# Kernel tuning notes

Measured on AMD Instinct MI355X. Metric: run time of the kernel, lower is better.

## Reference

```python
"""Hybrid bidirectional encoder trunk (DEPTH layers) applied to two request batches that share one set of weights.

Each layer: h = RMSNorm(x). A single combined input projection of h is partitioned into
  mixer A: 2-D neighbourhood attention on the (ROWS, GRID_W) token grid with a learned per-head 2-D relative position bias,
  mixer B: differential attention (two softmax maps, learned lambda, head-wise RMSNorm) with bidirectional ALiBi,
  mixer C: LongNet dilated sliding-window attention, three (window, dilation) head groups combined by softmax denominators, ALiBi,
  one SiLU gate path per mixer (width of that mixer's output) and three per-channel merge gates.
Branch output * SiLU(gate path) is projected to D_MODEL, branches are merged with sigmoid gates, one output projection, residual add.
Final RMSNorm.

Inputs : x_prompt (BATCH, SEQ, D_MODEL), x_sample (DEC_BATCH, DEC_SEQ, D_MODEL), per-layer weights stacked on a leading DEPTH axis.
Outputs: (y_prompt (BATCH, SEQ, D_MODEL), y_sample (DEC_BATCH, DEC_SEQ, D_MODEL)).
"""
import math
import jax, jax.numpy as jnp
from jax import lax
import numpy as np

D_MODEL = 1024
BATCH = 16
SEQ = 2048
DEPTH = 4
DEC_BATCH = 8
DEC_SEQ = 4096

GRID_W = 64
HEAD_DIM = 64
RMS_EPS = 1e-6
NEG_INF = -1e30

NA_HEADS = 8
NA_WIN_ROWS = 8
NA_WIN_COLS = 16
NA_COL_BLOCK = 16
NA_KEY_COLS = NA_COL_BLOCK + NA_WIN_COLS

DIFF_HEADS = 4
DIFF_Q_BLOCK = 128

DIL_PAIRS = ((128, 1), (512, 4), (2048, 16))
DIL_GROUPS = 3
DIL_HEADS = 4
DIL_Q_BLOCK = 64

A_W = NA_HEADS * HEAD_DIM
B_QK = DIFF_HEADS * 2 * HEAD_DIM
B_W = DIFF_HEADS * 2 * HEAD_DIM
C_QKV = DIL_GROUPS * DIL_HEADS * HEAD_DIM
C_W = DIL_HEADS * HEAD_DIM
N_BRANCH = 3
IN_SPLITS = (A_W, A_W, A_W, A_W, B_QK, B_QK, B_W, B_W, C_QKV, C_QKV, C_QKV, C_W, N_BRANCH * D_MODEL)
IN_WIDTH = 4 * A_W + 2 * B_QK + 2 * B_W + 3 * C_QKV + C_W + N_BRANCH * D_MODEL


def rms_norm(x, g):
    xf = x.astype(jnp.float32)
    y = xf * lax.rsqrt(jnp.mean(xf * xf, axis=-1, keepdims=True) + RMS_EPS)
    return (y * g.astype(jnp.float32)).astype(x.dtype)


def alibi_slopes(n):
    return jnp.asarray(2.0 ** (-8.0 * np.arange(1, n + 1) / n), dtype=jnp.float32)


def neighborhood_attention(q, k, v, rpb):
    b, l, h, dh = q.shape
    rows = l // GRID_W
    kh = min(NA_WIN_ROWS, rows)
    n_cb = GRID_W // NA_COL_BLOCK
    qcol = np.arange(GRID_W).reshape(n_cb, NA_COL_BLOCK)
    qstart = np.clip(qcol - NA_WIN_COLS // 2, 0, GRID_W - NA_WIN_COLS)
    kstart = np.clip(np.arange(n_cb) * NA_COL_BLOCK - NA_WIN_COLS // 2, 0, GRID_W - NA_KEY_COLS)
    kcol = kstart[:, None] + np.arange(NA_KEY_COLS)
    col_ok = (kcol[:, None, :] >= qstart[:, :, None]) & (kcol[:, None, :] < qstart[:, :, None] + NA_WIN_COLS)
    col_idx = np.clip(kcol[:, None, :] - qcol[:, :, None] + NA_WIN_COLS - 1, 0, 2 * NA_WIN_COLS - 2)
    mask = jnp.asarray(np.broadcast_to(col_ok[:, None, :, None, :], (n_cb, 1, NA_COL_BLOCK, kh, NA_KEY_COLS)).reshape(n_cb, 1, NA_COL_BLOCK, kh * NA_KEY_COLS))
    row_start = np.clip(np.arange(rows) - kh // 2, 0, rows - kh).astype(np.int32)
    qg = (q * dh ** -0.5).reshape(b, rows, n_cb, NA_COL_BLOCK, h, dh)
    kg = k.reshape(b, rows, GRID_W, h, dh)
    vg = v.reshape(b, rows, GRID_W, h, dh)
    rpb32 = rpb.astype(jnp.float32)

    def one_row(args):
        r, rs = args

        def gather_keys(x):
            x = lax.dynamic_slice_in_dim(x, rs, kh, axis=1)[:, :, kcol]
            return jnp.moveaxis(x, 1, 2).reshape(b, n_cb, kh * NA_KEY_COLS, h, dh)

        kb = gather_keys(kg)
        vb = gather_keys(vg)
        qr = lax.dynamic_index_in_dim(qg, r, axis=1, keepdims=False)
        s = jnp.einsum('bcqhe,bckhe->bchqk', qr, kb).astype(jnp.float32)
        row_off = rs + jnp.arange(kh, dtype=jnp.int32) - r
        bias = rpb32[:, row_off + NA_WIN_ROWS - 1][:, :, col_idx]
        bias = jnp.transpose(bias, (2, 0, 3, 1, 4)).reshape(n_cb, h, NA_COL_BLOCK, kh * NA_KEY_COLS)
        p = jax.nn.softmax(jnp.where(mask, s + bias, NEG_INF), axis=-1).astype(v.dtype)
        return jnp.einsum('bchqk,bckhe->bcqhe', p, vb)

    out = lax.map(one_row, (jnp.arange(rows, dtype=jnp.int32), jnp.asarray(row_start)))
    return jnp.moveaxis(out, 0, 1).reshape(b, l, h * dh)


def diff_attention(q, k, v, lam, slopes, g_diff, lam_init):
    b, l, h, _, dh = q.shape
    nq = l // DIFF_Q_BLOCK
    qb = jnp.moveaxis((q * dh ** -0.5).reshape(b, nq, DIFF_Q_BLOCK, h, 2, dh), 1, 0)
    kpos = jnp.arange(l, dtype=jnp.int32)

    def one_block(args):
        i, qi = args
        s = jnp.einsum('bqhme,bkhme->bhmqk', qi, k).astype(jnp.float32)
        qpos = i * DIFF_Q_BLOCK + jnp.arange(DIFF_Q_BLOCK, dtype=jnp.int32)
        dist = jnp.abs(qpos[:, None] - kpos[None, :]).astype(jnp.float32)
        a = jax.nn.softmax(s - slopes[None, :, None, None, None] * dist, axis=-1)
        w = (a[:, :, 0] - lam * a[:, :, 1]).astype(v.dtype)
        return jnp.einsum('bhqk,bkhe->bqhe', w, v)

    o = lax.map(one_block, (jnp.arange(nq, dtype=jnp.int32), qb))
    o = jnp.moveaxis(o, 0, 1).reshape(b, l, h, 2 * dh)
    o = rms_norm(o, g_diff) * (1.0 - lam_init)
    return o.reshape(b, l, h * 2 * dh)


def dilated_group_attention(q, k, v, window, dilation, slopes):
    b, l, h, dh = q.shape
    n = window // (2 * dilation)
    m = l // dilation
    nb = -(-m // DIL_Q_BLOCK)
    mp = nb * DIL_Q_BLOCK
    span = DIL_Q_BLOCK + 2 * n

    def to_classes(x):
        return jnp.moveaxis(x.reshape(b, m, dilation, h, dh), 2, 1)

    qc = jnp.pad(to_classes(q * dh ** -0.5), ((0, 0), (0, 0), (0, mp - m), (0, 0), (0, 0)))
    qc = qc.reshape(b, dilation, nb, DIL_Q_BLOCK, h, dh)
    pad_k = ((0, 0), (0, 0), (n, mp - m + n), (0, 0), (0, 0))
    idx = np.arange(nb)[:, None] * DIL_Q_BLOCK + np.arange(span)[None, :]
    kb = jnp.pad(to_classes(k), pad_k)[:, :, idx]
    vb = jnp.pad(to_classes(v), pad_k)[:, :, idx]
    s = jnp.einsum('bdnqhe,bdnkhe->bdnhqk', qc, kb).astype(jnp.float32)
    rel = (np.arange(span)[None, :] - n) - np.arange(DIL_Q_BLOCK)[:, None]
    mk = idx - n
    ok = (np.abs(rel)[None] <= n) & (mk[:, None, :] >= 0) & (mk[:, None, :] < m)
    bias = -slopes[:, None, None] * jnp.asarray(dilation * np.abs(rel), dtype=jnp.float32)
    s = jnp.where(jnp.asarray(ok)[None, None, :, None], s + bias[None, None, None], NEG_INF)
    lse = jax.nn.logsumexp(s, axis=-1)
    p = jnp.exp(s - lse[..., None]).astype(v.dtype)
    o = jnp.einsum('bdnhqk,bdnkhe->bdnqhe', p, vb).reshape(b, dilation, mp, h, dh)[:, :, :m]
    o = jnp.moveaxis(o, 1, 2).reshape(b, l, h, dh)
    lse = jnp.moveaxis(lse, -1, -2).reshape(b, dilation, mp, h)[:, :, :m]
    lse = jnp.moveaxis(lse, 1, 2).reshape(b, l, h)
    return o, lse


def dilated_attention(q, k, v, slopes):
    b, l, _, dh = q.shape
    outs, lses = [], []
    for g, (window, dilation) in enumerate(DIL_PAIRS):
        sl = slice(g * DIL_HEADS, (g + 1) * DIL_HEADS)
        o, lse = dilated_group_attention(q[:, :, sl], k[:, :, sl], v[:, :, sl], window, dilation, slopes[sl])
        outs.append(o)
        lses.append(lse)
    wts = jax.nn.softmax(jnp.stack(lses, axis=0), axis=0)
    o = jnp.sum(wts[..., None] * jnp.stack(outs, axis=0).astype(jnp.float32), axis=0)
    return o.astype(q.dtype).reshape(b, l, DIL_HEADS * dh)


def encoder_layer(x, lam_init, g_norm, w_in, b_gate, rpb, lam_qk, g_diff, w_br_a, w_br_b, w_br_c, w_out):
    b, t, _ = x.shape
    h = rms_norm(x, g_norm)
    u = h @ w_in
    offs = [int(o) for o in np.cumsum(IN_SPLITS)[:-1]]
    qa, ka, va, za, qb, kb, vb, zb, qc, kc, vc, zc, gl = jnp.split(u, offs, axis=-1)
    ya = neighborhood_attention(qa.reshape(b, t, NA_HEADS, HEAD_DIM), ka.reshape(b, t, NA_HEADS, HEAD_DIM),
                                va.reshape(b, t, NA_HEADS, HEAD_DIM), rpb)
    lq = lam_qk.astype(jnp.float32)
    lam = jnp.exp(jnp.sum(lq[0] * lq[1])) - jnp.exp(jnp.sum(lq[2] * lq[3])) + lam_init
    yb = diff_attention(qb.reshape(b, t, DIFF_HEADS, 2, HEAD_DIM), kb.reshape(b, t, DIFF_HEADS, 2, HEAD_DIM),
                        vb.reshape(b, t, DIFF_HEADS, 2 * HEAD_DIM), lam, alibi_slopes(DIFF_HEADS), g_diff, lam_init)
    nh_c = DIL_GROUPS * DIL_HEADS
    yc = dilated_attention(qc.reshape(b, t, nh_c, HEAD_DIM), kc.reshape(b, t, nh_c, HEAD_DIM),
                           vc.reshape(b, t, nh_c, HEAD_DIM), alibi_slopes(nh_c))
    pa = (ya * jax.nn.silu(za)) @ w_br_a
    pb = (yb * jax.nn.silu(zb)) @ w_br_b
    pc = (yc * jax.nn.silu(zc)) @ w_br_c
    gates = jax.nn.sigmoid((gl.reshape(b, t, N_BRANCH, D_MODEL) + b_gate).astype(jnp.float32)).astype(x.dtype)
    merged = gates[:, :, 0] * pa + gates[:, :, 1] * pb + gates[:, :, 2] * pc
    return x + merged @ w_out


def trunk(x, g_norm, w_in, b_gate, rpb, lam_qk, g_diff, w_br_a, w_br_b, w_br_c, w_out, g_final):
    for l in range(DEPTH):
        lam_init = 0.8 - 0.6 * math.exp(-0.3 * l)
        x = encoder_layer(x, lam_init, g_norm[l], w_in[l], b_gate[l], rpb[l], lam_qk[l], g_diff[l],
                          w_br_a[l], w_br_b[l], w_br_c[l], w_out[l])
    return rms_norm(x, g_final)


def setup_inputs(seed: int = 0) -> dict:
    key = jax.random.key(seed)
    ks = jax.random.split(key, 13)
    f32 = jnp.float32
    nrm = lambda k_, shape: jax.random.normal(k_, shape, dtype=f32)
    return {
        'x_prompt': nrm(ks[0], (BATCH, SEQ, D_MODEL)),
        'x_sample': nrm(ks[1], (DEC_BATCH, DEC_SEQ, D_MODEL)),
        'g_norm': 1.0 + 0.05 * nrm(ks[2], (DEPTH, D_MODEL)),
        'w_in': nrm(ks[3], (DEPTH, D_MODEL, IN_WIDTH)) * D_MODEL ** -0.5,
        'b_gate': 0.1 * nrm(ks[4], (DEPTH, N_BRANCH, D_MODEL)),
        'rpb': 0.1 * nrm(ks[5], (DEPTH, NA_HEADS, 2 * NA_WIN_ROWS - 1, 2 * NA_WIN_COLS - 1)),
        'lam_qk': 0.1 * nrm(ks[6], (DEPTH, 4, HEAD_DIM)),
        'g_diff': 1.0 + 0.05 * nrm(ks[7], (DEPTH, 2 * HEAD_DIM)),
        'w_br_a': nrm(ks[8], (DEPTH, A_W, D_MODEL)) * A_W ** -0.5,
        'w_br_b': nrm(ks[9], (DEPTH, B_W, D_MODEL)) * B_W ** -0.5,
        'w_br_c': nrm(ks[10], (DEPTH, C_W, D_MODEL)) * C_W ** -0.5,
        'w_out': nrm(ks[11], (DEPTH, D_MODEL, D_MODEL)) * D_MODEL ** -0.5,
        'g_final': 1.0 + 0.05 * nrm(ks[12], (D_MODEL,)),
    }


def reference(x_prompt, x_sample, g_norm, w_in, b_gate, rpb, lam_qk, g_diff, w_br_a, w_br_b, w_br_c, w_out, g_final):
    y_prompt = trunk(x_prompt, g_norm, w_in, b_gate, rpb, lam_qk, g_diff, w_br_a, w_br_b, w_br_c, w_out, g_final)
    y_sample = trunk(x_sample, g_norm, w_in, b_gate, rpb, lam_qk, g_diff, w_br_a, w_br_b, w_br_c, w_out, g_final)
    return (y_prompt, y_sample)
```

## Files before the change

kernel.hip:

```cpp
#include <hip/hip_runtime.h>
#include <hip/hip_cooperative_groups.h>
#include <cstdio>
namespace cg = cooperative_groups;
#ifndef PROBE_B
#define PROBE_B 1
#endif
#ifndef PROBE_AC
#define PROBE_AC 1
#endif
#ifndef PROBE_P1
#define PROBE_P1 1
#endif
#ifndef PROBE_3A
#define PROBE_3A 1
#endif
#ifndef PROBE_SMALL
#define PROBE_SMALL 1
#endif
#ifndef PROBE_3B
#define PROBE_3B 1
#endif
#ifndef PROBE_ATT
#define PROBE_ATT 1
#endif
// ... 518 lines not shown
  for (int dt = 0; dt < 4; ++dt) {
    o[dt] = mfma32(*(const LAS bf16x8*)(vb + rd + dt * 32 * TB_ROW + (sub * 2) * 32), pk0, o[dt]);
    o[dt] = mfma32(*(const LAS bf16x8*)(vb + rd + dt * 32 * TB_ROW + (sub * 2 + 1) * 32), pk1, o[dt]);
  }
}

__device__ __forceinline__ void attn_b_pass(const Params& p, int L, int seq, int h, int mp, int qblk, int tq, int tid, float slope2, LAS unsigned char* lds, f32x16 (&o)[4], float& linv) {
  const int lane = tid & 63, q = lane & 31, half = lane >> 5;
  const size_t tokbase = (size_t)seq * L;
  bf16x8 qf[4];
  { const bf16_t* qp = p.u + (tokbase + tq) * UW + U_QB + h * 128 + mp * 64 + half * 8;
#pragma unroll
    for (int ks = 0; ks < 4; ++ks) qf[ks] = ld16(qp + ks * 16); }
  const int spart = tid & 7, srow = tid >> 3;
  const bf16_t* kg = p.u + (tokbase + srow) * UW + U_KB + h * 128 + mp * 64 + spart * 8;
  const bf16_t* vg = p.vt + ((size_t)seq * VW + V_B + h * 128 + srow) * L + spart * 8;
  const int kst = srow * TB_ROW + spart * 16;
  const int vst = srow * TB_ROW + ((spart >> 1) * 16 + (spart & 1) * 4) * 2;
  const int rd = q * TB_ROW + half * 16;
#pragma unroll
  for (int dt = 0; dt < 4; ++dt) o[dt] = zero16();
  float mrun = -1e30f, lrun = 0.f;
  f32x16 bp;
#pragma unroll
  for (int i = 0; i < 16; ++i) bp[i] = slope2 * (float)((i >> 2) * 8 + (i & 3));
  const int ntile = L >> 6, t0 = qblk * 4, nR = ntile - t0;
  auto tile_of = [&](int idx) { return idx < nR ? t0 + idx : (t0 - 1) - (idx - nR); };
  bf16x8 krA, vrA0, vrA1, krB, vrB0, vrB1;
  auto gload = [&](int idx, bf16x8& kr, bf16x8& v0, bf16x8& v1) { const int kn = tile_of(idx) * 64; kr = ld16(kg + (size_t)kn * UW); v0 = ld16(vg + kn); v1 = ld16(vg + (size_t)64 * L + kn); };
  auto lwrite = [&](int buf, const bf16x8& kr, const bf16x8& v0, const bf16x8& v1) {
    LAS unsigned char* kb = lds + LDS_K + buf * KB_BYTES; LAS unsigned char* vb = lds + LDS_V + buf * VB_BYTES;
    *(LAS bf16x8*)(kb + kst) = kr;
    *(LAS bf16x4*)(vb + vst) = __builtin_shufflevector(v0, v0, 0, 1, 2, 3); *(LAS bf16x4*)(vb + vst + 16) = __builtin_shufflevector(v0, v0, 4, 5, 6, 7);
    *(LAS bf16x4*)(vb + vst + 64 * TB_ROW) = __builtin_shufflevector(v1, v1, 0, 1, 2, 3); *(LAS bf16x4*)(vb + vst + 64 * TB_ROW + 16) = __builtin_shufflevector(v1, v1, 4, 5, 6, 7);
  };
  auto compute = [&](int idx, int buf) {
    const int k0 = tile_of(idx) * 64;
    const LAS unsigned char* kb = lds + LDS_K + buf * KB_BYTES;
    const LAS unsigned char* vb = lds + LDS_V + buf * VB_BYTES;
    if (idx < 4) {
#pragma unroll
      for (int sub = 0; sub < 2; ++sub) {
        f32x16 sc = zero16();
#pragma unroll
        for (int ks = 0; ks < 4; ++ks) sc = mfma32(*(const LAS bf16x8*)(kb + rd + sub * 32 * TB_ROW + ks * 32), qf[ks], sc);
        const float d0 = (float)(k0 + sub * 32 + half * 4 - tq);
#pragma unroll
        for (int i = 0; i < 16; ++i) sc[i] -= slope2 * fabsf(d0 + (float)((i >> 2) * 8 + (i & 3)));
        float al; bf16x8 pk[2];
        softmax_tile(sc, mrun, lrun, al, pk[0], pk[1]);
        if (__builtin_amdgcn_ballot_w64(al != 1.0f) != 0) {
#pragma unroll
          for (int dt = 0; dt < 4; ++dt) o[dt] *= al;
        }
#pragma unroll
        for (int dt = 0; dt < 4; ++dt)
#pragma unroll
          for (int s2 = 0; s2 < 2; ++s2) o[dt] = mfma32(*(const LAS bf16x8*)(vb + rd + dt * 32 * TB_ROW + (sub * 2 + s2) * 32), pk[s2], o[dt]);
      }
    } else if (idx < nR) {
#pragma unroll
      for (int sub = 0; sub < 2; ++sub) b_far_subtile<1>(kb, vb, rd, sub, qf, bp, slope2, (float)(k0 + sub * 32 + half * 4 - tq), mrun, lrun, o);
    } else {
#pragma unroll
      for (int sub = 0; sub < 2; ++sub) b_far_subtile<-1>(kb, vb, rd, sub, qf, bp, slope2, (float)(k0 + sub * 32 + half * 4 - tq), mrun, lrun, o);
    }
  };
  gload(0, krA, vrA0, vrA1);
  gload(1, krB, vrB0, vrB1);
  lwrite(0, krA, vrA0, vrA1);
  asm volatile("" : "+v"(qf[0]), "+v"(qf[1]), "+v"(qf[2]), "+v"(qf[3]));
  asm volatile("" : "+v"(krB), "+v"(vrB0), "+v"(vrB1));
  __syncthreads();
#pragma unroll 1
  for (int idx = 0; idx < ntile; idx += 2) {
    if (idx + 2 < ntile) gload(idx + 2, krA, vrA0, vrA1);
    compute(idx, 0);
    lwrite(1, krB, vrB0, vrB1);
    __syncthreads();
    if (idx + 3 < ntile) gload(idx + 3, krB, vrB0, vrB1);
    compute(idx + 1, 1);
    if (idx + 2 < ntile) lwrite(0, krA, vrA0, vrA1);
    __syncthreads();
  }
  linv = frcp(lrun + __shfl_xor(lrun, 32));
}
__device__ void attn_b_block(const Params& p, int layer, int L, int seq, int h, int qblk, LAS unsigned char* lds) {
  const int tid = opaque_tid(), lane = tid & 63, wid = __builtin_amdgcn_readfirstlane(tid >> 6);
  const int q = lane & 31, half = lane >> 5;
  const size_t tokbase = (size_t)seq * L;
  const int tq = qblk * 256 + wid * 32 + q;
  const float slope2 = exp2f(-2.0f * (float)(h + 1)) * LOG2E;
  f32x16 o0[4]; float li0, li1;
  LAS u32x4* park = (LAS u32x4*)(lds + LDS_ATT_END) + wid * 512 + lane;
  attn_b_pass(p, L, seq, h, 0, qblk, tq, tid, slope2, lds, o0, li0);
#pragma unroll
  for (int dt = 0; dt < 4; ++dt)
#pragma unroll
    for (int g2 = 0; g2 < 2; ++g2) {
      u32x4 pk;
#pragma unroll
      for (int k = 0; k < 4; ++k) pk[k] = cvt_pk_bf16(o0[dt][g2 * 8 + 2 * k] * li0, o0[dt][g2 * 8 + 2 * k + 1] * li0);
      park[(dt * 2 + g2) * 64] = pk;
    }
  attn_b_pass(p, L, seq, h, 1, qblk, tq, tid, slope2, lds, o0, li1);
  const float c1 = p.lam[layer] * li1;
  const int tid2 = opaque_tid(), half2 = (tid2 >> 5) & 1;
  const size_t tok2 = (size_t)seq * L + qblk * 256 + (tid2 >> 6) * 32 + (tid2 & 31);
  float ss = 0.f;
#pragma unroll
  for (int dt = 0; dt < 4; ++dt)
#pragma unroll
    for (int g2 = 0; g2 < 2; ++g2) {
      const u32x4 pk = park[(dt * 2 + g2) * 64];
#pragma unroll
      for (int k = 0; k < 4; ++k) {
        const float va = bf_lo(pk[k]) - o0[dt][g2 * 8 + 2 * k] * c1, vb = bf_hi(pk[k]) - o0[dt][g2 * 8 + 2 * k + 1] * c1;
        o0[dt][g2 * 8 + 2 * k] = va; o0[dt][g2 * 8 + 2 * k + 1] = vb; ss += va * va + vb * vb;
      }
    }
  ss += __shfl_xor(ss, 32);
  const float rn = rsqrtf(ss * (1.0f / 128.0f) + 1e-6f) * p.lam[4 + layer];
  const float* gd = p.g_diff + layer * 128;
  bf16_t* yrow = p.yg + tok2 * YW + 512 + h * 128;
  const bf16_t* zrow = p.u + tok2 * UW + U_ZB + h * 128;
#pragma unroll
  for (int dt = 0; dt < 4; ++dt)
#pragma unroll
    for (int g4 = 0; g4 < 4; ++g4) {
      const int dim = dt * 32 + g4 * 8 + half2 * 4;
      const u32x2 zr = *(const u32x2*)(zrow + dim);
      const f32x4 gv = *(const f32x4*)(gd + dim);
      const float y0 = o0[dt][g4 * 4 + 0] * rn * gv[0] * silu(bf_lo(zr[0]));
      const float y1 = o0[dt][g4 * 4 + 1] * rn * gv[1] * silu(bf_hi(zr[0]));
      const float y2 = o0[dt][g4 * 4 + 2] * rn * gv[2] * silu(bf_lo(zr[1]));
      const float y3 = o0[dt][g4 * 4 + 3] * rn * gv[3] * silu(bf_hi(zr[1]));
      u32x2 pk = {cvt_pk_bf16(y0, y1), cvt_pk_bf16(y2, y3)};
      *(u32x2*)(yrow + dim) = pk;
    }
}

constexpr int LDS_AK = 0, LDS_AV = LDS_AK + 2 * KB_BYTES, LDS_ATAB = LDS_AV + 2 * KB_BYTES, ATAB_ROW = 128;
__device__ void attn_a_block(const Params& p, int layer, int L, int seq, int h, int r0, LAS unsigned char* lds) {
  const int tid = opaque_tid(), lane = tid & 63, wid = __builtin_amdgcn_readfirstlane(tid >> 6);
  const int q = lane & 31, half = lane >> 5;
  const size_t tokbase = (size_t)seq * L;
  const int rows = L >> 6;
  const int r = r0 + (wid >> 1), cb2 = wid & 1;
  int rs = r - 4; rs = rs < 0 ? 0 : (rs > rows - 8 ? rows - 8 : rs);
  int kr_lo = r0 - 4; kr_lo = kr_lo < 0 ? 0 : (kr_lo > rows - 8 ? rows - 8 : kr_lo);
  int kr_hi = r0 - 1; kr_hi = (kr_hi < 0 ? 0 : (kr_hi > rows - 8 ? rows - 8 : kr_hi)) + 7;
  const int qcol = cb2 * 32 + q, tq = r * 64 + qcol;
  int qstart = qcol - 8; qstart = qstart < 0 ? 0 : (qstart > 48 ? 48 : qstart);
  bf16x8 qf[4];
  { const bf16_t* qp = p.u + (tokbase + tq) * UW + U_QA + h * 64 + half * 8;
#pragma unroll
    for (int ks = 0; ks < 4; ++ks) qf[ks] = ld16(qp + ks * 16); }
  {
    LAS float* tab = (LAS float*)(lds + LDS_ATAB);
    const float* rpb = p.rpb + ((size_t)layer * 8 + h) * 15 * 31;
    for (int idx = tid; idx < 15 * ATAB_ROW; idx += 512) { const int row = idx >> 7, cc = (idx & 127) - 48; tab[idx] = (cc >= 0 && cc <= 30) ? rpb[row * 31 + cc] * LOG2E : 0.f; }
  }
  const int spart = tid & 7, srow = tid >> 3;
  const bf16_t* kg = p.u + (tokbase + srow) * UW + U_KA + h * 64 + spart * 8;
  const bf16_t* vg = p.vt + ((size_t)seq * VW + V_A + h * 64 + srow) * L + spart * 8;
  const int kst = srow * TB_ROW + spart * 16;
  const int vst = srow * TB_ROW + ((spart >> 1) * 16 + (spart & 1) * 4) * 2;
  const int rd = q * TB_ROW + half * 16;
  f32x16 o[2] = {zero16(), zero16()};
  float mrun = -1e30f, lrun = 0.f;
  bf16x8 kr_, vr_;
  kr_ = ld16(kg + (size_t)(kr_lo * 64) * UW); vr_ = ld16(vg + kr_lo * 64);
  *(LAS bf16x8*)(lds + LDS_AK + kst) = kr_;
  *(LAS bf16x4*)(lds + LDS_AV + vst) = __builtin_shufflevector(vr_, vr_, 0, 1, 2, 3); *(LAS bf16x4*)(lds + LDS_AV + vst + 16) = __builtin_shufflevector(vr_, vr_, 4, 5, 6, 7);
  asm volatile("" : "+v"(qf[0]), "+v"(qf[1]), "+v"(qf[2]), "+v"(qf[3]));
  __syncthreads();
#pragma unroll 1
  for (int kr = kr_lo; kr <= kr_hi; ++kr) {
    const int it = kr - kr_lo;
    const bool more = (kr < kr_hi);
    if (more) { kr_ = ld16(kg + (size_t)((kr + 1) * 64) * UW); vr_ = ld16(vg + (kr + 1) * 64); }
    const LAS unsigned char* kb = lds + LDS_AK + (it & 1) * KB_BYTES;
    const LAS unsigned char* vb = lds + LDS_AV + (it & 1) * KB_BYTES;
    if (kr >= rs && kr < rs + 8) {
      const LAS float* trow = (const LAS float*)(lds + LDS_ATAB) + (kr - r + 7) * ATAB_ROW + (half * 4 - qcol + 15 + 48);
#pragma unroll
      for (int seg = 0; seg < 2; ++seg) {
        f32x16 sc = zero16();
#pragma unroll
        for (int ks = 0; ks < 4; ++ks) sc = mfma32(*(const LAS bf16x8*)(kb + rd + seg * 32 * TB_ROW + ks * 32), qf[ks], sc);
#pragma unroll
        for (int ii = 0; ii < 16; ++ii) {
          const int kcol = seg * 32 + (ii >> 2) * 8 + half * 4 + (ii & 3);
          const bool ok = (kcol >= qstart) && (kcol < qstart + 16);
          sc[ii] = ok ? sc[ii] + trow[seg * 32 + (ii >> 2) * 8 + (ii & 3)] : -INFINITY;
        }
        float al; bf16x8 pk[2];
        softmax_tile(sc, mrun, lrun, al, pk[0], pk[1]);
        if (__builtin_amdgcn_ballot_w64(al != 1.0f) != 0) { o[0] *= al; o[1] *= al; }
#pragma unroll
        for (int dt = 0; dt < 2; ++dt)
#pragma unroll
          for (int s2 = 0; s2 < 2; ++s2) o[dt] = mfma32(*(const LAS bf16x8*)(vb + rd + dt * 32 * TB_ROW + (seg * 2 + s2) * 32), pk[s2], o[dt]);
      }
    }
    if (more) {
      LAS unsigned char* kbn = lds + LDS_AK + ((it + 1) & 1) * KB_BYTES; LAS unsigned char* vbn = lds + LDS_AV + ((it + 1) & 1) * KB_BYTES;
      *(LAS bf16x8*)(kbn + kst) = kr_;
      *(LAS bf16x4*)(vbn + vst) = __builtin_shufflevector(vr_, vr_, 0, 1, 2, 3); *(LAS bf16x4*)(vbn + vst + 16) = __builtin_shufflevector(vr_, vr_, 4, 5, 6, 7);
    }
    __syncthreads();
  }
  const float c = frcp(lrun + __shfl_xor(lrun, 32));
  bf16_t* yrow = p.yg + (tokbase + tq) * YW + h * 64;
  const bf16_t* zrow = p.u + (tokbase + tq) * UW + U_ZA + h * 64;
#pragma unroll
  for (int dt = 0; dt < 2; ++dt)
#pragma unroll
    for (int g4 = 0; g4 < 4; ++g4) {
      const int dim = dt * 32 + g4 * 8 + half * 4;
      const u32x2 zr = *(const u32x2*)(zrow + dim);
      const float y0 = o[dt][g4 * 4 + 0] * c * silu(bf_lo(zr[0]));
      const float y1 = o[dt][g4 * 4 + 1] * c * silu(bf_hi(zr[0]));
      const float y2 = o[dt][g4 * 4 + 2] * c * silu(bf_lo(zr[1]));
      const float y3 = o[dt][g4 * 4 + 3] * c * silu(bf_hi(zr[1]));
      u32x2 pk = {cvt_pk_bf16(y0, y1), cvt_pk_bf16(y2, y3)};
      *(u32x2*)(yrow + dim) = pk;
    }
}

__device__ void attn_c_unit(const Params& p, int L, int lshift, int seq, int g, int h, int rr, int mblk, int lane) {
  const int q = lane & 31, half = lane >> 5;
  const size_t tokbase = (size_t)seq * L;
  const int ds = (g == 0) ? 0 : (g == 1 ? 2 : 4), d = 1 << ds, M = L >> ds;
  const int hh = g * 4 + h;
  const int m0 = mblk * 32, mq = m0 + q, tq = mq * d + rr;
  const bf16_t* urow = p.u + (tokbase + tq) * UW;
  bf16x8 qf[4];
#pragma unroll
  for (int ks = 0; ks < 4; ++ks) qf[ks] = ld16(urow + U_QC + hh * 64 + ks * 16 + half * 8);
  f32x16 o[2] = {zero16(), zero16()};
  float mrun = -1e30f, lrun = 0.f;
  const float coef = exp2f(-(2.0f / 3.0f) * (float)(hh + 1)) * (float)d * LOG2E;
  const bf16_t* vbase = p.vt + ((size_t)seq * VW + V_C + hh * 64 + q) * L + (size_t)rr * M;
  bf16x8 kf[5][4];
#pragma unroll
  for (int j = 0; j < 5; ++j) {
    int mkl = m0 - 64 + 32 * j + q; mkl = mkl < 0 ? 0 : (mkl > M - 1 ? M - 1 : mkl);
    const bf16_t* kp = p.u + (tokbase + (size_t)mkl * d + rr) * UW + U_KC + hh * 64 + half * 8;
#pragma unroll
    for (int ks = 0; ks < 4; ++ks) kf[j][ks] = ld16(kp + ks * 16);
  }
  bf16x8 vf[2][2][2];
  auto load_v = [&](int j, bf16x8 (&dst)[2][2]) {
#pragma unroll
    for (int dt = 0; dt < 2; ++dt)
#pragma unroll
      for (int s2 = 0; s2 < 2; ++s2) {
        int pa = m0 - 64 + 32 * j + s2 * 16 + half * 4, pb = pa + 8;
        pa = pa < 0 ? 0 : (pa > M - 4 ? M - 4 : pa); pb = pb < 0 ? 0 : (pb > M - 4 ? M - 4 : pb);
        const bf16_t* vp = vbase + (size_t)(dt * 32) * L;
        dst[dt][s2] = ld8x2(vp + pa, vp + pb);
      }
  };
  load_v(0, vf[0]);
#pragma unroll
  for (int j = 0; j < 5; ++j) {
    if (j + 1 < 5) load_v(j + 1, vf[(j + 1) & 1]);
    const int mk0 = m0 - 64 + 32 * j;
    if (mk0 + 32 <= 0 || mk0 >= M) continue;
    f32x16 s = zero16();
#pragma unroll
    for (int ks = 0; ks < 4; ++ks) s = mfma32(kf[j][ks], qf[ks], s);
#pragma unroll
    for (int ii = 0; ii < 16; ++ii) {
      const int mk = mk0 + (ii >> 2) * 8 + half * 4 + (ii & 3);
      const int rel = mk - mq; const int ar = rel < 0 ? -rel : rel;
      const bool ok = (mk >= 0) && (mk < M) && (ar <= 64);
      s[ii] = ok ? s[ii] - coef * (float)ar : -INFINITY;
    }
    float alpha; bf16x8 pk[2];
    softmax_tile(s, mrun, lrun, alpha, pk[0], pk[1]);
#pragma unroll
    for (int dt = 0; dt < 2; ++dt) {
      o[dt] *= alpha;
#pragma unroll
      for (int s2 = 0; s2 < 2; ++s2) o[dt] = mfma32(vf[j & 1][dt][s2], pk[s2], o[dt]);
    }
  }
  const float lt = lrun + __shfl_xor(lrun, 32);
  const float c = frcp(lt);
  bf16_t* orow = p.oc + (tokbase + tq) * 768 + hh * 64;
#pragma unroll
  for (int dt = 0; dt < 2; ++dt)
#pragma unroll
    for (int g4 = 0; g4 < 4; ++g4) {
      const int dim = dt * 32 + g4 * 8 + half * 4;
      u32x2 pk = {cvt_pk_bf16(o[dt][g4 * 4 + 0] * c, o[dt][g4 * 4 + 1] * c), cvt_pk_bf16(o[dt][g4 * 4 + 2] * c, o[dt][g4 * 4 + 3] * c)};
      *(u32x2*)(orow + dim) = pk;
    }
  if (half == 0) p.lse[(tokbase + tq) * 12 + hh] = mrun + log2f(lt);
}

__device__ void phase_attn(const Params& p, int layer, int L, int lshift, LAS unsigned char* lds) {
  const int tiles = L >> 5;
  const int nseq = TC >> lshift;
  const int nw = gridDim.x * 8;
  int w, lane;
  { const int qblks = L >> 8, npairs = nseq * 4, nunits = npairs * qblks;
    for (int rep = 0; rep < PROBE_B; ++rep)
    for (int b = blockIdx.x; b < nunits; b += gridDim.x) {
      int pair, qblk;
      if ((gridDim.x & 7) == 0 && (npairs & 7) == 0 && nunits == (int)gridDim.x) { const int xcd = b & 7, j = b >> 3; pair = xcd * (npairs >> 3) + j / qblks; qblk = j % qblks; }
      else { pair = b / qblks; qblk = b % qblks; }
      attn_b_block(p, layer, L, pair >> 2, pair & 3, qblk, lds);
    }
  }
  { const int tid = opaque_tid(); lane = tid & 63; w = blockIdx.x * 8 + __builtin_amdgcn_readfirstlane(tid >> 6); }
  for (int rep = 0; rep < PROBE_AC; ++rep) {
  { const int rgs = L >> 8, nunits = nseq * 8 * rgs;
    for (int b = blockIdx.x; b < nunits; b += gridDim.x) { const int sh = b / rgs, rg = b % rgs; attn_a_block(p, layer, L, sh >> 3, sh & 7, rg * 4, lds); }
  }
  { const int tid = opaque_tid(); lane = tid & 63; w = blockIdx.x * 8 + __builtin_amdgcn_readfirstlane(tid >> 6); }
  for (int uc = w; uc < nseq * 12 * tiles; uc += nw) {
    const int idx = uc % tiles, sgh = uc / tiles;
    const int seq = sgh / 12, gh = sgh % 12, g = gh >> 2, h = gh & 3;
    const int ds = (g == 0) ? 0 : (g == 1 ? 2 : 4);
    const int mb = (L >> ds) >> 5;
    attn_c_unit(p, L, lshift, seq, g, h, idx / mb, idx % mb, lane);
  }
  }
}

__device__ void phase_combine(const Params& p) {
  const int gt = blockIdx.x * 512 + opaque_tid(), ngt = gridDim.x * 512;
  for (int it = gt; it < TC * 32; it += ngt) {
    const int tok = it >> 5, sub = it & 31, h = sub >> 3, d8 = (sub & 7) * 8;
    const float* ls = p.lse + (size_t)tok * 12;
    const float l0 = ls[h], l1 = ls[4 + h], l2 = ls[8 + h];
    const float mx = fmaxf(l0, fmaxf(l1, l2));
    const float w0 = fexp2(l0 - mx), w1 = fexp2(l1 - mx), w2 = fexp2(l2 - mx);
    const float inv = frcp(w0 + w1 + w2);
    const bf16_t* ob = p.oc + (size_t)tok * 768 + h * 64 + d8;
    const u32x4 a = *(const u32x4*)ob, b = *(const u32x4*)(ob + 256), c = *(const u32x4*)(ob + 512);
    const u32x4 z = *(const u32x4*)(p.u + (size_t)tok * UW + U_ZC + h * 64 + d8);
    u32x4 r;
#pragma unroll
    for (int k = 0; k < 4; ++k) {
      const float vlo = (w0 * bf_lo(a[k]) + w1 * bf_lo(b[k]) + w2 * bf_lo(c[k])) * inv * silu(bf_lo(z[k]));
      const float vhi = (w0 * bf_hi(a[k]) + w1 * bf_hi(b[k]) + w2 * bf_hi(c[k])) * inv * silu(bf_hi(z[k]));
      r[k] = cvt_pk_bf16(vlo, vhi);
    }
    *(u32x4*)(p.yg + (size_t)tok * YW + 1024 + h * 64 + d8) = r;
  }
}


#define XB_TMO      128
#define XB_XCNT(j)  (256  + 64 * (j))
#define XB_XSUB(j)  (1280 + 64 * (j))
#define XB_XGEN(j)  (2304 + 64 * (j))
#define XB_TOP      3328
#define XB_TOPGEN   3392
#define XCD_BAR_WORDS 3456
#define XB_SPIN_CAP (1u << 18)
__device__ __forceinline__ unsigned xb_ld(unsigned* p)              { return __hip_atomic_load(p, __ATOMIC_RELAXED, __HIP_MEMORY_SCOPE_AGENT); }
__device__ __forceinline__ unsigned xb_add(unsigned* p, unsigned v) { return __hip_atomic_fetch_add(p, v, __ATOMIC_RELAXED, __HIP_MEMORY_SCOPE_AGENT); }
__device__ __forceinline__ unsigned xb_xcc_id() { return (unsigned)__builtin_amdgcn_s_getreg((3 << 11) | 20) & 0xFu; }
#define XB_SPIN(cond, bar) do { unsigned _sp = 0; while (cond) { __builtin_amdgcn_s_sleep(1); \
    if ((++_sp & 255u) == 0u) { if (xb_ld(&(bar)[XB_TMO])) break; if (_sp > XB_SPIN_CAP) { atomicAdd(&(bar)[XB_TMO], 1u); break; } } } } while (0)
struct XcdBarrier { unsigned* bar; unsigned x; volatile LAS unsigned* st; };
__device__ __forceinline__ XcdBarrier xcd_barrier_post(unsigned* bar, volatile LAS unsigned* st) {
  XcdBarrier b; b.bar = bar; b.x = xb_xcc_id(); b.st = st;
  if (opaque_tid() == 0) (void)xb_add(&bar[XB_XCNT(b.x)], 1u);
  return b;
}
__device__ __forceinline__ void xcd_barrier_complete(unsigned* bar, unsigned x, unsigned& nloc, unsigned& nx) {
  const unsigned G = gridDim.x * gridDim.y * gridDim.z;
  unsigned sum, cnt, mine, sp = 0u;
  for (;;) {
    sum = 0u; cnt = 0u; mine = 0u;
#pragma unroll
    for (unsigned j = 0; j < 16; ++j) { const unsigned c = xb_ld(&bar[XB_XCNT(j)]); sum += c; cnt += (c > 0u) ? 1u : 0u; mine = (j == x) ? c : mine; }
    if (sum == G) break;
    __builtin_amdgcn_s_sleep(1);
    if ((++sp & 255u) == 0u) { if (xb_ld(&bar[XB_TMO])) break; if (sp > XB_SPIN_CAP) { atomicAdd(&bar[XB_TMO], 1u); break; } }
  }
  nloc = mine > 0u ? mine : 1u; nx = cnt > 0u ? cnt : 1u;
}
__device__ __forceinline__ void xcd_barrier(const XcdBarrier& b) {
  asm volatile("s_waitcnt vmcnt(0)" ::: "memory");
  __syncthreads();
  if (opaque_tid() == 0) {
    unsigned* bar = b.bar;
    __builtin_amdgcn_s_waitcnt(0);
    unsigned nloc = b.st[0], nx = b.st[1];
    if (nloc == 0u) { xcd_barrier_complete(bar, b.x, nloc, nx); b.st[0] = nloc; b.st[1] = nx; }
    const unsigned old = xb_add(&bar[XB_XSUB(b.x)], 1u);
    const unsigned gen = old / nloc;
    if (old + 1u == (gen + 1u) * nloc) {
      __builtin_amdgcn_fence(__ATOMIC_RELEASE, "agent");
      asm volatile("s_waitcnt vmcnt(0)" ::: "memory");
      const unsigned og = xb_add(&bar[XB_TOP], 1u);
      const unsigned tg = og / nx;
      if (og + 1u == (tg + 1u) * nx) xb_add(&bar[XB_TOPGEN], 1u);
      else XB_SPIN(xb_ld(&bar[XB_TOPGEN]) == tg, bar);
      __builtin_amdgcn_fence(__ATOMIC_ACQUIRE, "agent");
      xb_add(&bar[XB_XGEN(b.x)], 1u);
      asm volatile("s_waitcnt vmcnt(0)" ::: "memory");
    } else {
      XB_SPIN(xb_ld(&bar[XB_XGEN(b.x)]) == gen, bar);
      __builtin_amdgcn_fence(__ATOMIC_ACQUIRE, "agent");
      asm volatile("s_waitcnt vmcnt(0)" ::: "memory");
    }
  }
  __syncthreads();
}

__global__ void __launch_bounds__(512) fwd_megakernel(Params p) {
  __shared__ __attribute__((aligned(16))) unsigned char smem[LDS_ATT_TOTAL > pg8::STAGE_BYTES ? LDS_ATT_TOTAL : pg8::STAGE_BYTES];
  __shared__ __attribute__((aligned(16))) unsigned xb_words[4];
  cg::grid_group grid = cg::this_grid();
  if (threadIdx.x == 0) { xb_words[0] = 0u; xb_words[1] = 0u; xb_words[2] = 0u; xb_words[3] = 0u; }
  if ((threadIdx.x & 63) == 0) g_wid_table[hw_wave_slot()] = (int)(threadIdx.x >> 6);
  __syncthreads();
  const XcdBarrier xb = xcd_barrier_post(p.bar, (volatile LAS unsigned*)xb_words);
#define GSYNC() do { for (int rep_ = 0; rep_ < PROBE_SYNC; ++rep_) xcd_barrier(xb); } while (0)
  LAS unsigned char* lds = (LAS unsigned char*)smem;
  for (int rep = 0; rep < PROBE_SMALL; ++rep) phase_prep(p, (LAS float*)smem);
  for (int rep = 0; rep < PROBE_SMALL; ++rep) phase_x(p, 0);
  grid.sync();
  for (int chunk = 0; chunk < NCHUNK; ++chunk) {
    const int L = chunk < 2 ? 2048 : 4096, lshift = chunk < 2 ? 11 : 12;
    const float* xin = (chunk < 2) ? p.xp + (size_t)chunk * TC * DM : p.xs + (size_t)(chunk - 2) * TC * DM;
    float* xres = p.out + (size_t)chunk * TC * DM;
    float* ssq = p.ssq + (size_t)chunk * TC * 16;
    for (int layer = 0; layer < DEPTH; ++layer) {
      {
        for (int rep = 0; rep < PROBE_P1; ++rep) {
        { pg8::Gemm g{p.xb, p.wt_in + (size_t)layer * INW * DM, TC, UW, DM, 0, lshift};
          pg8::StaticOrder S; S.init(TC, UW, gridDim.x, blockIdx.x);
          EpiU E{p.u, p.rinv + (size_t)chunk * TC, p.b_gate + (size_t)layer * 3 * DM};
          pg8::gemm_phase(lds, g, S, E); }
        {
          pg8::Gemm g{p.wt_in + ((size_t)layer * INW + UW) * DM, p.xb, VW, TC, DM, 1, lshift};
          pg8::StaticOrder S; S.init(VW, TC, gridDim.x, (blockIdx.x + (gridDim.x >> 2)) % gridDim.x);
          EpiVT E{p.vt, p.rinv + (size_t)chunk * TC, L, lshift};
          pg8::gemm_phase(lds, g, S, E); }
        if (rep + 1 < PROBE_P1) GSYNC();
        }
      }
      GSYNC();
      for (int rep = 0; rep < PROBE_ATT; ++rep) { phase_attn(p, layer, L, lshift, lds);
      GSYNC(); }
      for (int rep = 0; rep < PROBE_SMALL; ++rep) phase_combine(p);
      GSYNC();
      {
        pg8::Gemm g{p.yg, p.wt_br + (size_t)layer * DM * YW, TC, DM, YW, 0, 0};
        pg8::StaticOrder S; S.init(TC, DM, gridDim.x, blockIdx.x);
        EpiMerge E{p.u, p.merged};
        for (int rep = 0; rep < PROBE_3A; ++rep) pg8::gemm_phase(lds, g, S, E);
      }
      GSYNC();
      {
        pg8::Gemm g{p.merged, p.wt_out + (size_t)layer * DM * DM, TC, DM, DM, 0, 0};
        pg8::StaticOrder S; S.init(TC, DM, gridDim.x, blockIdx.x);
        EpiRes E{layer == 0 ? xin : (const float*)xres, xres, p.xb, ssq};
        pg8::gemm_phase(lds, g, S, E);
        if (PROBE_3B > 1 && layer == 0) { for (int rep = 0; rep < 4 * (PROBE_3B - 1); ++rep) pg8::gemm_phase(lds, g, S, E); }
      }
      GSYNC();
      if (layer + 1 < DEPTH) { phase_rinv(p, chunk); GSYNC(); }
    }
    phase_final(p, chunk);
    if (chunk + 1 < NCHUNK) { for (int rep = 0; rep < PROBE_SMALL; ++rep) phase_x(p, chunk + 1); GSYNC(); }
  }
}

extern "C" void kernel_launch(void* const* d_in, const int* in_sizes, int n_in, void* d_out, int out_size, void* d_ws, size_t ws_size, hipStream_t stream) {
  (void)in_sizes; (void)n_in; (void)out_size;
  static int grid_blocks = 0;
  if (!grid_blocks) {
    int dev = 0, cus = 0, per_cu = 0;
    hipGetDevice(&dev);
    hipDeviceGetAttribute(&cus, hipDeviceAttributeMultiprocessorCount, dev);
    hipOccupancyMaxActiveBlocksPerMultiprocessor(&per_cu, fwd_megakernel, 512, 0);
    if (per_cu < 1) per_cu = 1;
    grid_blocks = cus * per_cu;
    if (grid_blocks > 256) grid_blocks = 256;
  }
  Params p{};
  p.xp = (const float*)d_in[0]; p.xs = (const float*)d_in[1]; p.g_norm = (const float*)d_in[2]; p.w_in = (const float*)d_in[3];
  p.b_gate = (const float*)d_in[4]; p.rpb = (const float*)d_in[5]; p.lam_qk = (const float*)d_in[6]; p.g_diff = (const float*)d_in[7];
  p.w_br_a = (const float*)d_in[8]; p.w_br_b = (const float*)d_in[9]; p.w_br_c = (const float*)d_in[10]; p.w_out = (const float*)d_in[11];
  p.g_final = (const float*)d_in[12];
  p.out = (float*)d_out;
  char* w = (char*)d_ws; size_t off = 0;
  auto take = [&](size_t bytes) { char* r = w + off; off += (bytes + 255) & ~(size_t)255; return r; };
  p.wt_in = (bf16_t*)take((size_t)DEPTH * INW * DM * 2);
  p.wt_br = (bf16_t*)take((size_t)DEPTH * DM * YW * 2);
  p.wt_out = (bf16_t*)take((size_t)DEPTH * DM * DM * 2);
  p.xb = (bf16_t*)take((size_t)TC * DM * 2);
  p.u = (bf16_t*)take((size_t)TC * UW * 2);
  p.vt = (bf16_t*)take((size_t)TC * VW * 2);
  p.yg = (bf16_t*)take((size_t)TC * YW * 2);
  p.oc = (bf16_t*)take((size_t)TC * 768 * 2);
  p.merged = (bf16_t*)take((size_t)TC * DM * 2);
  p.lse = (float*)take((size_t)TC * 12 * 4);
  p.ssq = (float*)take((size_t)NTOK * 16 * 4);
  p.lam = (float*)take(256);
  p.rinv = (float*)take((size_t)NTOK * 4);
  p.bar = (unsigned*)take((size_t)XCD_BAR_WORDS * 4);
  if (off > ws_size) fprintf(stderr, "workspace too small: need %zu have %zu\n", off, ws_size);
  hipMemsetAsync(p.bar, 0, (size_t)XCD_BAR_WORDS * 4, stream);
  void* args[] = {&p};
  hipError_t e = hipLaunchCooperativeKernel((void*)fwd_megakernel, dim3(grid_blocks), dim3(512), args, 0, stream);
  if (e != hipSuccess) fprintf(stderr, "cooperative launch failed: %s (grid %d)\n", hipGetErrorString(e), grid_blocks);
}
```

Measured before the change: 14.98 ms.

## Stage dilated-attention K/V tiles in LDS per 256-query block

Replaces the per-wave dilated attention unit with a block-level version in which all eight waves share the K and transposed V rows for a 256-position window, cooperatively loaded into LDS with a 64-position halo. Each wave then computes its 32 queries against five 32-key tiles read from LDS. The goal is to cut redundant global loads of K/V across neighbouring query tiles. In exchange it adds block barriers and LDS traffic, and work is now scheduled per block instead of per wave.

```diff
diff --git a/kernel.hip b/kernel.hip
--- a/kernel.hip
+++ b/kernel.hip
@@ -844,6 +844,84 @@
   if (half == 0) p.lse[(tokbase + tq) * 12 + hh] = mrun + log2f(lt);
 }
 
+constexpr int CV_ROW = 784;
+constexpr int LDS_CK = 0, LDS_CV = 384 * TB_ROW;
+__device__ void attn_c_block(const Params& p, int L, int lshift, int seq, int g, int h, int pblk, LAS unsigned char* lds) {
+  const int tid = opaque_tid(), lane = tid & 63, wid = __builtin_amdgcn_readfirstlane(tid >> 6);
+  const int q = lane & 31, half = lane >> 5;
+  const size_t tokbase = (size_t)seq * L;
+  const int ds = (g == 0) ? 0 : (g == 1 ? 2 : 4), d = 1 << ds, M = L >> ds;
+  const int hh = g * 4 + h;
+  const int p0 = pblk * 256;
+  {
+    const int part = tid & 7;
+#pragma unroll
+    for (int c = 0; c < 6; ++c) {
+      const int row = (tid >> 3) + c * 64;
+      int pp = p0 - 64 + row; pp = pp < 0 ? 0 : (pp > L - 1 ? L - 1 : pp);
+      const int tok = ((pp & (M - 1)) << ds) + (pp >> (lshift - ds));
+      const bf16x8 v = ld16(p.u + (tokbase + tok) * UW + U_KC + hh * 64 + part * 8);
+      *(LAS bf16x8*)(lds + LDS_CK + row * TB_ROW + part * 16) = v;
+    }
+#pragma unroll
+    for (int c = 0; c < 6; ++c) {
+      const int idx = tid + c * 512, dim = idx / 48, c8 = idx % 48;
+      int pp = p0 - 64 + c8 * 8; pp = pp < 0 ? 0 : (pp > L - 8 ? L - 8 : pp);
+      const bf16x8 v = ld16(p.vt + ((size_t)seq * VW + V_C + hh * 64 + dim) * L + pp);
+      LAS unsigned char* dst = lds + LDS_CV + dim * CV_ROW + ((c8 >> 1) * 16 + (c8 & 1) * 4) * 2;
+      *(LAS bf16x4*)dst = __builtin_shufflevector(v, v, 0, 1, 2, 3); *(LAS bf16x4*)(dst + 16) = __builtin_shufflevector(v, v, 4, 5, 6, 7);
+    }
+  }
+  const int pw = p0 + wid * 32;
+  const int rr = pw >> (lshift - ds), m0 = pw & (M - 1), mq = m0 + q, tq = mq * d + rr;
+  bf16x8 qf[4];
+  { const bf16_t* qp = p.u + (tokbase + tq) * UW + U_QC + hh * 64 + half * 8;
+#pragma unroll
+    for (int ks = 0; ks < 4; ++ks) qf[ks] = ld16(qp + ks * 16); }
+  f32x16 o[2] = {zero16(), zero16()};
+  float mrun = -1e30f, lrun = 0.f;
+  const float coef = exp2f(-(2.0f / 3.0f) * (float)(hh + 1)) * (float)d * LOG2E;
+  __syncthreads();
+#pragma unroll
+  for (int j = 0; j < 5; ++j) {
+    const int mk0 = m0 - 64 + 32 * j;
+    if (mk0 + 32 <= 0 || mk0 >= M) continue;
+    const LAS unsigned char* kb = lds + LDS_CK + ((wid + j) * 32 + q) * TB_ROW + half * 16;
+    f32x16 sc = zero16();
+#pragma unroll
+    for (int ks = 0; ks < 4; ++ks) sc = mfma32(*(const LAS bf16x8*)(kb + ks * 32), qf[ks], sc);
+#pragma unroll
+    for (int ii = 0; ii < 16; ++ii) {
+      const int mk = mk0 + (ii >> 2) * 8 + half * 4 + (ii & 3);
+      const int rel = mk - mq; const int ar = rel < 0 ? -rel : rel;
+      const bool ok = (mk >= 0) && (mk < M) && (ar <= 64);
+      sc[ii] = ok ? sc[ii] - coef * (float)ar : -INFINITY;
+    }
+    float alpha; bf16x8 pk[2];
+    softmax_tile(sc, mrun, lrun, alpha, pk[0], pk[1]);
+#pragma unroll
+    for (int dt = 0; dt < 2; ++dt) {
+      o[dt] *= alpha;
+#pragma unroll
+      for (int s2 = 0; s2 < 2; ++s2)
+        o[dt] = mfma32(*(const LAS bf16x8*)(lds + LDS_CV + (dt * 32 + q) * CV_ROW + ((wid + j) * 32 + s2 * 16) * 2 + half * 16), pk[s2], o[dt]);
+    }
+  }
+  __syncthreads();
+  const float lt = lrun + __shfl_xor(lrun, 32);
+  const float c = frcp(lt);
+  bf16_t* orow = p.oc + (tokbase + tq) * 768 + hh * 64;
+#pragma unroll
+  for (int dt = 0; dt < 2; ++dt)
+#pragma unroll
+    for (int g4 = 0; g4 < 4; ++g4) {
+      const int dim = dt * 32 + g4 * 8 + half * 4;
+      u32x2 pk = {cvt_pk_bf16(o[dt][g4 * 4 + 0] * c, o[dt][g4 * 4 + 1] * c), cvt_pk_bf16(o[dt][g4 * 4 + 2] * c, o[dt][g4 * 4 + 3] * c)};
+      *(u32x2*)(orow + dim) = pk;
+    }
+  if (half == 0) p.lse[(tokbase + tq) * 12 + hh] = mrun + log2f(lt);
+}
+
 __device__ void phase_attn(const Params& p, int layer, int L, int lshift, LAS unsigned char* lds) {
   const int tiles = L >> 5;
   const int nseq = TC >> lshift;
@@ -864,12 +942,12 @@
     for (int b = blockIdx.x; b < nunits; b += gridDim.x) { const int sh = b / rgs, rg = b % rgs; attn_a_block(p, layer, L, sh >> 3, sh & 7, rg * 4, lds); }
   }
   { const int tid = opaque_tid(); lane = tid & 63; w = blockIdx.x * 8 + __builtin_amdgcn_readfirstlane(tid >> 6); }
-  for (int uc = w; uc < nseq * 12 * tiles; uc += nw) {
-    const int idx = uc % tiles, sgh = uc / tiles;
-    const int seq = sgh / 12, gh = sgh % 12, g = gh >> 2, h = gh & 3;
-    const int ds = (g == 0) ? 0 : (g == 1 ? 2 : 4);
-    const int mb = (L >> ds) >> 5;
-    attn_c_unit(p, L, lshift, seq, g, h, idx / mb, idx % mb, lane);
+  { const int pbs = L >> 8, nunits = nseq * 12 * pbs;
+    for (int b = blockIdx.x; b < nunits; b += gridDim.x) {
+      const int pblk = b % pbs, sgh = b / pbs;
+      const int seq = sgh / 12, gh = sgh % 12;
+      attn_c_block(p, L, lshift, seq, gh >> 2, gh & 3, pblk, lds);
+    }
   }
   }
 }
```

After: 14.78 ms. About the same (-1.4%).
